# Optimization experiments

Hardware: AMD Instinct MI355X
Metric: run time of the kernel (lower is better)

The kernel has to match this reference:

```python
"""Hybrid bidirectional encoder trunk: DEPTH layers of parallel head groups.

Each layer: RMSNorm -> one combined input projection whose columns are split among
three head groups (A: grouped-query attention with per-head RMS-normalised q/k and
2-D axial rotary over the token grid; B: multi-head latent attention with low-rank
compressed q/kv and a decoupled axial-rotary key shared across heads; C: differential
attention with learned lambda and symmetric ALiBi) -> concatenation over head groups
-> one output projection -> residual add; then RMSNorm -> gated MLP with a centred
depthwise width-3 convolution between up-projection and activation -> residual add.
A final RMSNorm closes the trunk.

Input  x: (BATCH, SEQ, D_MODEL) float32; per-layer weights stacked on a leading DEPTH axis.
Output   : (BATCH, SEQ, D_MODEL).
"""
import math
import jax, jax.numpy as jnp
from jax import lax
import numpy as np

D_MODEL = 1024
BATCH = 8
SEQ = 4096
DEPTH = 2

GRID_W = 64
Q_BLOCK = 128
HEAD_DIM = 64
N_HEADS_A = 8
N_KV_A = 2
N_HEADS_B = 4
MLA_Q_RANK = 192
MLA_KV_RANK = 128
MLA_NOPE = 64
MLA_ROPE = 32
MLA_V = 64
N_HEADS_C = 4
DIFF_QK = 32
DIFF_V = 64
D_FF = 2816
CONV_W = 3
ROPE_BASE = 10000.0
EPS = 1e-6
A_WIDTH = N_HEADS_A * HEAD_DIM + 2 * N_KV_A * HEAD_DIM
B_WIDTH = MLA_Q_RANK + MLA_KV_RANK + MLA_ROPE
C_WIDTH = 2 * N_HEADS_C * 2 * DIFF_QK + N_HEADS_C * DIFF_V
IN_WIDTH = A_WIDTH + B_WIDTH + C_WIDTH
MIX_WIDTH = N_HEADS_A * HEAD_DIM + N_HEADS_B * MLA_V + N_HEADS_C * DIFF_V


def rmsnorm(x, g):
    xf = x.astype(jnp.float32)
    y = xf * lax.rsqrt(jnp.mean(xf * xf, axis=-1, keepdims=True) + EPS)
    return (y * g.astype(jnp.float32)).astype(x.dtype)


def softmax_f32(logits, scale, dtype):
    return jax.nn.softmax(logits.astype(jnp.float32) * scale, axis=-1).astype(dtype)


def axial_rope_tables(rows, cols, dim):
    nf = dim // 4
    inv = ROPE_BASE ** (-jnp.arange(nf, dtype=jnp.float32) / nf)
    ar = rows.astype(jnp.float32)[:, None] * inv
    ac = cols.astype(jnp.float32)[:, None] * inv
    return (jnp.cos(ar), jnp.sin(ar), jnp.cos(ac), jnp.sin(ac))


def _rotate(v, c, s):
    h = v.shape[-1] // 2
    v1, v2 = v[..., :h], v[..., h:]
    return jnp.concatenate([v1 * c - v2 * s, v2 * c + v1 * s], axis=-1)


def apply_axial_rope(x, tabs):
    S = x.shape[1]
    shp = (S,) + (1,) * (x.ndim - 3) + (-1,)
    cr, sr, cc, sc = [t.reshape(shp) for t in tabs]
    xf = x.astype(jnp.float32)
    half = x.shape[-1] // 2
    out = jnp.concatenate([_rotate(xf[..., :half], cr, sr), _rotate(xf[..., half:], cc, sc)], axis=-1)
    return out.astype(x.dtype)


def to_blocks(x):
    B, S = x.shape[:2]
    return jnp.moveaxis(x.reshape((B, S // Q_BLOCK, Q_BLOCK) + x.shape[2:]), 1, 0)


def from_blocks(o):
    nb, B, blk = o.shape[:3]
    return jnp.moveaxis(o, 0, 1).reshape((B, nb * blk) + o.shape[3:])


def gqa_axial_mixer(qa, ka, va, q_gain, k_gain, tabs):
    B, S, _ = qa.shape
    G = N_HEADS_A // N_KV_A
    q = apply_axial_rope(rmsnorm(qa.reshape(B, S, N_HEADS_A, HEAD_DIM), q_gain), tabs)
    k = apply_axial_rope(rmsnorm(ka.reshape(B, S, N_KV_A, HEAD_DIM), k_gain), tabs)
    v = va.reshape(B, S, N_KV_A, HEAD_DIM)
    scale = HEAD_DIM ** -0.5

    def block(qb):
        qg = qb.reshape(qb.shape[0], Q_BLOCK, N_KV_A, G, HEAD_DIM)
        logits = jnp.einsum('bqkgd,bskd->bkgqs', qg, k)
        p = softmax_f32(logits, scale, v.dtype)
        o = jnp.einsum('bkgqs,bskd->bqkgd', p, v)
        return o.reshape(qb.shape[0], Q_BLOCK, N_HEADS_A * HEAD_DIM)

    return from_blocks(lax.map(block, to_blocks(q)))


def mla_mixer(cq, ckv, kr, q_gain, w_uq, kv_gain, w_ukv, tabs):
    B, S, _ = cq.shape
    q = (rmsnorm(cq, q_gain) @ w_uq).reshape(B, S, N_HEADS_B, MLA_NOPE + MLA_ROPE)
    qn = q[..., :MLA_NOPE]
    qr = apply_axial_rope(q[..., MLA_NOPE:], tabs)
    kv = (rmsnorm(ckv, kv_gain) @ w_ukv).reshape(B, S, N_HEADS_B, MLA_NOPE + MLA_V)
    kn, v = kv[..., :MLA_NOPE], kv[..., MLA_NOPE:]
    kr = apply_axial_rope(kr, tabs)
    scale = (MLA_NOPE + MLA_ROPE) ** -0.5

    def block(args):
        qnb, qrb = args
        logits = jnp.einsum('bqhd,bshd->bhqs', qnb, kn) + jnp.einsum('bqhr,bsr->bhqs', qrb, kr)
        p = softmax_f32(logits, scale, v.dtype)
        return jnp.einsum('bhqs,bshe->bqhe', p, v)

    o = from_blocks(lax.map(block, (to_blocks(qn), to_blocks(qr))))
    return o.reshape(B, S, N_HEADS_B * MLA_V)


def diff_alibi_mixer(qc, kc, vc, lq1, lk1, lq2, lk2, subln, lam_init, pos):
    B, S, _ = qc.shape
    q = qc.reshape(B, S, N_HEADS_C, 2, DIFF_QK)
    k = kc.reshape(B, S, N_HEADS_C, 2, DIFF_QK)
    v = vc.reshape(B, S, N_HEADS_C, DIFF_V)
    f32 = jnp.float32
    lam = (jnp.exp(jnp.sum(lq1.astype(f32) * lk1.astype(f32)))
           - jnp.exp(jnp.sum(lq2.astype(f32) * lk2.astype(f32))) + lam_init)
    slopes = 2.0 ** (-8.0 * jnp.arange(1, N_HEADS_C + 1, dtype=f32) / N_HEADS_C)
    scale = DIFF_QK ** -0.5

    def block(args):
        qb, qp = args
        logits = jnp.einsum('bqhid,bshid->bhiqs', qb, k).astype(f32) * scale
        bias = -slopes[:, None, None, None] * jnp.abs(qp[:, None] - pos[None, :])[None, None]
        p = jax.nn.softmax(logits + bias, axis=-1)
        a = (p[:, :, 0] - lam * p[:, :, 1]).astype(v.dtype)
        return jnp.einsum('bhqs,bshe->bqhe', a, v)

    o = from_blocks(lax.map(block, (to_blocks(q), pos.reshape(S // Q_BLOCK, Q_BLOCK))))
    o = rmsnorm(o, subln) * (1.0 - lam_init)
    return o.reshape(B, S, N_HEADS_C * DIFF_V)


def conv_gated_mlp(h, w_up, conv_w, conv_b, w_down):
    u = h @ w_up
    up = jnp.pad(u, ((0, 0), (1, 1), (0, 0)))
    u = up[:, :-2] * conv_w[0] + up[:, 1:-1] * conv_w[1] + up[:, 2:] * conv_w[2] + conv_b
    g, val = u[..., :D_FF], u[..., D_FF:]
    return (jax.nn.silu(g) * val) @ w_down


def setup_inputs(seed: int = 0) -> dict:
    key = jax.random.key(seed)
    ks = jax.random.split(key, 21)

    def nrm(k, shape, scale):
        return scale * jax.random.normal(k, shape, jnp.float32)

    def gain(k, shape):
        return 1.0 + 0.02 * jax.random.normal(k, shape, jnp.float32)

    L = DEPTH
    return dict(
        x=jax.random.normal(ks[0], (BATCH, SEQ, D_MODEL), jnp.float32),
        norm_attn=gain(ks[1], (L, D_MODEL)),
        w_in=nrm(ks[2], (L, D_MODEL, IN_WIDTH), D_MODEL ** -0.5),
        q_norm_a=gain(ks[3], (L, HEAD_DIM)),
        k_norm_a=gain(ks[4], (L, HEAD_DIM)),
        q_a_norm_b=gain(ks[5], (L, MLA_Q_RANK)),
        w_uq_b=nrm(ks[6], (L, MLA_Q_RANK, N_HEADS_B * (MLA_NOPE + MLA_ROPE)), MLA_Q_RANK ** -0.5),
        kv_a_norm_b=gain(ks[7], (L, MLA_KV_RANK)),
        w_ukv_b=nrm(ks[8], (L, MLA_KV_RANK, N_HEADS_B * (MLA_NOPE + MLA_V)), MLA_KV_RANK ** -0.5),
        lambda_q1_c=nrm(ks[9], (L, DIFF_QK), 0.1),
        lambda_k1_c=nrm(ks[10], (L, DIFF_QK), 0.1),
        lambda_q2_c=nrm(ks[11], (L, DIFF_QK), 0.1),
        lambda_k2_c=nrm(ks[12], (L, DIFF_QK), 0.1),
        subln_c=gain(ks[13], (L, DIFF_V)),
        w_out=nrm(ks[14], (L, MIX_WIDTH, D_MODEL), MIX_WIDTH ** -0.5),
        norm_ffn=gain(ks[15], (L, D_MODEL)),
        w_up=nrm(ks[16], (L, D_MODEL, 2 * D_FF), D_MODEL ** -0.5),
        conv_w=nrm(ks[17], (L, CONV_W, 2 * D_FF), CONV_W ** -0.5),
        conv_b=nrm(ks[18], (L, 2 * D_FF), 0.01),
        w_down=nrm(ks[19], (L, D_FF, D_MODEL), D_FF ** -0.5),
        final_norm=gain(ks[20], (D_MODEL,)),
    )


def reference(x, norm_attn, w_in, q_norm_a, k_norm_a, q_a_norm_b, w_uq_b, kv_a_norm_b, w_ukv_b,
              lambda_q1_c, lambda_k1_c, lambda_q2_c, lambda_k2_c, subln_c, w_out,
              norm_ffn, w_up, conv_w, conv_b, w_down, final_norm):
    B, S, _ = x.shape
    ROWS = S // GRID_W
    rows = jnp.repeat(jnp.arange(ROWS, dtype=jnp.int32), GRID_W)
    cols = jnp.tile(jnp.arange(GRID_W, dtype=jnp.int32), ROWS)
    tabs_a = axial_rope_tables(rows, cols, HEAD_DIM)
    tabs_b = axial_rope_tables(rows, cols, MLA_ROPE)
    pos = jnp.arange(S, dtype=jnp.float32)
    sizes = [N_HEADS_A * HEAD_DIM, N_KV_A * HEAD_DIM, N_KV_A * HEAD_DIM,
             MLA_Q_RANK, MLA_KV_RANK, MLA_ROPE,
             N_HEADS_C * 2 * DIFF_QK, N_HEADS_C * 2 * DIFF_QK, N_HEADS_C * DIFF_V]
    splits = [int(c) for c in np.cumsum(sizes)[:-1]]

    for l in range(DEPTH):
        lam_init = 0.8 - 0.6 * math.exp(-0.3 * l)
        h = rmsnorm(x, norm_attn[l])
        z = h @ w_in[l]
        qa, ka, va, cq, ckv, kr, qc, kc, vc = jnp.split(z, splits, axis=-1)
        o_a = gqa_axial_mixer(qa, ka, va, q_norm_a[l], k_norm_a[l], tabs_a)
        o_b = mla_mixer(cq, ckv, kr, q_a_norm_b[l], w_uq_b[l], kv_a_norm_b[l], w_ukv_b[l], tabs_b)
        o_c = diff_alibi_mixer(qc, kc, vc, lambda_q1_c[l], lambda_k1_c[l], lambda_q2_c[l],
                               lambda_k2_c[l], subln_c[l], lam_init, pos)
        x = x + jnp.concatenate([o_a, o_b, o_c], axis=-1) @ w_out[l]
        h = rmsnorm(x, norm_ffn[l])
        x = x + conv_gated_mlp(h, w_up[l], conv_w[l], conv_b[l], w_down[l])

    return rmsnorm(x, final_norm)
```

## Files before the change

### kernel.hip

```cpp
#include <hip/hip_runtime.h>
#include <hip/hip_cooperative_groups.h>
#include <stdint.h>
#include <math.h>
#include <stdio.h>
namespace cg = cooperative_groups;

typedef unsigned short bf16_t;
typedef short bf16x8 __attribute__((ext_vector_type(8)));
typedef short s16x4 __attribute__((ext_vector_type(4)));
typedef float f32x4 __attribute__((ext_vector_type(4)));
typedef float f32x16 __attribute__((ext_vector_type(16)));
typedef unsigned u32x4 __attribute__((ext_vector_type(4)));
typedef unsigned u32x2 __attribute__((ext_vector_type(2)));
typedef __bf16 bf2_t __attribute__((ext_vector_type(2)));
typedef float f32x2 __attribute__((ext_vector_type(2)));
#define DI __device__ __forceinline__

constexpr int M_TOK = 32768, SEQ = 4096, DM = 1024, INW = 1888, INWP = 2048, DFF = 2816, DFF2 = 5632;
constexpr float EPS = 1e-6f;
constexpr float LOG2E = 1.4426950408889634f;
constexpr int NTHR = 512, NWAVE = NTHR / 64;
constexpr int XLD = 1024 + 64, ALD = DFF + 64;

constexpr size_t SZ_WIN = (size_t)2 * INWP * XLD * 2, SZ_WUQ = (size_t)2 * 512 * 192 * 2, SZ_WUKV = (size_t)2 * 512 * 128 * 2,
// ... 64 lines not shown
        ss = wave_sum(ss, lane);
        if (lane < 16) SSX[(size_t)row * 16 + lane] = (lane == 0) ? ss : 0.f;
    }
}
DI void final_norm(float* X, const float* __restrict__ g, const float* SSX, int wv) {
    const int tid_ = tid_opaque(wv);
    const int lane = tid_ & 63, gw = bid_opaque() * NWAVE + (tid_ >> 6), nw = gridDim.x * NWAVE;
    for (int row = gw; row < M_TOK; row += nw) {
        float ss = (lane < 16) ? SSX[(size_t)row * 16 + lane] : 0.f;
        ss = wave_sum(ss, lane);
        const float rstd = rsqrtf(ss * (1.0f / 1024.0f) + EPS);
        f32x4* xr = (f32x4*)(X + (size_t)row * 1024);
#pragma unroll
        for (int i = 0; i < 4; ++i) { const f32x4 gv = ((const f32x4*)g)[lane + 64 * i]; xr[lane + 64 * i] = xr[lane + 64 * i] * rstd * gv; }
    }
}
DI float row_rstd(const float* ssx, int m) {
    const f32x4* pp = (const f32x4*)(ssx + (size_t)m * 16);
    const f32x4 a = (pp[0] + pp[1]) + (pp[2] + pp[3]);
    return rsqrtf(((a[0] + a[1]) + (a[2] + a[3])) * (1.0f / 1024.0f) + EPS);
}

constexpr int GSTR = 128, GOP = 256 * GSTR;
constexpr int SMEM_BYTES = 4 * GOP;
constexpr int SMEM_CONV = 256 * 132 * 4;
constexpr int SMEM_TOTAL = SMEM_CONV > SMEM_BYTES ? SMEM_CONV : SMEM_BYTES;

DI void gemm_mainloop(const bf16_t* __restrict__ Ab, const unsigned (&aoff)[4], const bool (&av)[4], const bf16_t* __restrict__ Bb, unsigned boff, int ldb, int nk, unsigned char* smem, f32x4 (&acc)[8][4], int tid) {
    const int lane = tid & 63, wid = tid >> 6, wr = wid >> 2, wc = wid & 3;
    const int lrow = tid >> 3, lc = tid & 7;
    u32x4 ra[4], rb[4];
#pragma unroll
    for (int i = 0; i < 8; ++i)
#pragma unroll
        for (int j = 0; j < 4; ++j) acc[i][j] = (f32x4){0.f, 0.f, 0.f, 0.f};
    const u32x4 zero4 = {0u, 0u, 0u, 0u};
#define G_LOAD(KT) { _Pragma("unroll") for (int i = 0; i < 4; ++i) { const u32x4 t_ = *(const u32x4*)((const unsigned char*)Ab + (size_t)(aoff[i] + (unsigned)((KT) * 128))); ra[i] = av[i] ? t_ : zero4; rb[i] = *(const u32x4*)((const unsigned char*)Bb + (size_t)(boff + (unsigned)(i * 128 * ldb) + (unsigned)((KT) * 128))); } }
#define G_WRITE(BUF) { int so_ = (BUF) * 2 * GOP + wboff; asm volatile("" : "+v"(so_)); unsigned char* wb_ = smem + so_; _Pragma("unroll") for (int i = 0; i < 4; ++i) { *(u32x4*)(wb_ + i * 64 * GSTR) = ra[i]; *(u32x4*)(wb_ + GOP + i * 64 * GSTR) = rb[i]; } }
    const int wboff = lrow * GSTR + ((lc ^ (lrow & 7)) << 4);
    const int foff = (lane & 15) * GSTR;
    const int fsw[2] = {(((lane >> 4)) ^ (lane & 7)) << 4, (((lane >> 4) + 4) ^ (lane & 7)) << 4};
    G_LOAD(0);
    G_WRITE(0);
    __syncthreads();
    for (int kt = 0; kt < nk; ++kt) {
        { const int kl = (kt + 1 < nk) ? kt + 1 : nk - 1; G_LOAD(kl); }
        const unsigned char* sa = smem + (kt & 1) * 2 * GOP + wr * 128 * GSTR + foff;
        const unsigned char* sb = smem + (kt & 1) * 2 * GOP + GOP + wc * 64 * GSTR + foff;
        int so_ = ((kt + 1) & 1) * 2 * GOP + wboff; asm volatile("" : "+v"(so_));
        unsigned char* wb_ = smem + so_;
#pragma unroll
        for (int kk = 0; kk < 2; ++kk) {
            bf16x8 af[8], bfr[4];
#pragma unroll
            for (int i = 0; i < 4; ++i) bfr[i] = *(const bf16x8*)(sb + i * 16 * GSTR + fsw[kk]);
#pragma unroll
            for (int i = 0; i < 8; ++i) af[i] = *(const bf16x8*)(sa + i * 16 * GSTR + fsw[kk]);
#pragma unroll
            for (int mi = 0; mi < 8; ++mi) {
#pragma unroll
                for (int ni = 0; ni < 4; ++ni) acc[mi][ni] = __builtin_amdgcn_mfma_f32_16x16x32_bf16(bfr[ni], af[mi], acc[mi][ni], 0, 0, 0);
                if (kk == 1) { if (mi < 4) *(u32x4*)(wb_ + mi * 64 * GSTR) = ra[mi]; else *(u32x4*)(wb_ + GOP + (mi - 4) * 64 * GSTR) = rb[mi - 4]; }
            }
        }
        __builtin_amdgcn_sched_group_barrier(0x008, 32, 0);
#pragma unroll
        for (int g = 0; g < 8; ++g) { __builtin_amdgcn_sched_group_barrier(0x008, 4, 0); __builtin_amdgcn_sched_group_barrier(0x200, 1, 0); }
        __syncthreads();
    }
#undef G_LOAD
#undef G_WRITE
}

template <class Epi>
DI void gemm_tile(const bf16_t* __restrict__ A, int lda, const bf16_t* __restrict__ Bt, int ldb, int K, int m0, int n0, unsigned char* smem, const Epi& epi, int wv) {
    const int tid = tid_opaque(wv), lane = tid & 63, wid = tid >> 6, wr = wid >> 2, wc = wid & 3;
    const int lrow = tid >> 3, lc = tid & 7;
    unsigned aoff[4];
    const bool av[4] = {true, true, true, true};
#pragma unroll
    for (int i = 0; i < 4; ++i) aoff[i] = (unsigned)((lrow + 64 * i) * lda + lc * 8) * 2u;
    const unsigned boff = (unsigned)(lrow * ldb + lc * 8) * 2u;
    f32x4 acc[8][4];
    gemm_mainloop(A + (size_t)m0 * lda, aoff, av, Bt + (size_t)n0 * ldb, boff, ldb, K / 64, smem, acc, tid);
    epi(acc, m0 + wr * 128, n0 + wc * 64, lane);
}

template <class Epi>
DI void gemm_phase(const bf16_t* A, int lda, const bf16_t* Bt, int ldb, int K, int Mrows, int Ncols, unsigned char* smem, const Epi& epi, int wv) {
    const int nN = Ncols / 256, nM = Mrows / 256;
    const int bid = bid_opaque(), G = gridDim.x;
    const int xcd = bid & 7, lb = bid >> 3, nlb = G >> 3, mper = nM >> 3, nloc = mper * nN;
    for (int j = lb; j < nloc; j += nlb) {
        const int g = j / (4 * nN), rem = j - g * 4 * nN;
        const int mt = xcd * mper + g * 4 + (rem & 3), nt = rem >> 2;
        gemm_tile(A, lda, Bt, ldb, K, mt * 256, nt * 256, smem, epi, wv);
    }
}

DI float dot4(f32x4 a) { return (a[0] * a[0] + a[1] * a[1]) + (a[2] * a[2] + a[3] * a[3]); }
DI void st4bf(bf16_t* dst, f32x4 v) { u32x2 w; w.x = pk2(v[0], v[1]); w.y = pk2(v[2], v[3]); *(u32x2*)dst = w; }

struct EpiResid2 {
    const float* Xin; float* Xout; bf16_t* XB; float* SSX;
    DI void operator()(const f32x4 (&acc)[8][4], int mb, int nb, int lane) const {
        const int q = lane >> 4;
#pragma unroll
        for (int mi = 0; mi < 8; ++mi) {
            const int m = mb + mi * 16 + (lane & 15);
            float ss = 0.f;
#pragma unroll
            for (int ni = 0; ni < 4; ++ni) {
                const size_t o = (size_t)m * 1024 + nb + ni * 16 + q * 4;
                f32x4 r = *(const f32x4*)(Xin + o);
                r += acc[mi][ni];
                *(f32x4*)(Xout + o) = r;
                st4bf(XB + (size_t)m * XLD + nb + ni * 16 + q * 4, r);
                ss += dot4(r);
            }
            ss += shflx(ss, 16, lane); ss += shflx(ss, 32, lane);
            if (q == 0) SSX[(size_t)m * 16 + (nb >> 6)] = ss;
        }
    }
};

struct EpiInProj {
    const float *ssx, *tab, *gq, *gk;
    bf16_t *QA, *KA, *VA, *CQ, *CKV, *KB, *QC, *KC, *VC;
    float *sscq, *ssckv;
    DI void operator()(const f32x4 (&acc)[8][4], int mb, int nb, int lane) const {
        const int q = lane >> 4, ml = lane & 15;
        const float qsA = 0.125f * LOG2E, qsC = 0.17677669529663687f * LOG2E;
        if (nb < 640) {
            const bool isq = nb < 512;
            const int head = isq ? (nb >> 6) : ((nb - 512) >> 6);
            const float* g = isq ? gq : gk;
            f32x4 gv[4];
#pragma unroll
            for (int ni = 0; ni < 4; ++ni) gv[ni] = *(const f32x4*)(g + ni * 16 + q * 4);
#pragma unroll
            for (int mi = 0; mi < 8; ++mi) {
                const int m = mb + mi * 16 + ml, b = m >> 12, s = m & 4095;
                const float rs = row_rstd(ssx, m);
                f32x4 v[4];
                float ss = 0.f;
#pragma unroll
                for (int ni = 0; ni < 4; ++ni) { v[ni] = acc[mi][ni] * rs; ss += dot4(v[ni]); }
                ss += shflx(ss, 16, lane); ss += shflx(ss, 32, lane);
                const float r2 = rsqrtf(ss * (1.0f / 64.0f) + EPS);
#pragma unroll
                for (int ni = 0; ni < 4; ++ni) v[ni] = v[ni] * r2 * gv[ni];
                const float* tr = tab + (s >> 6) * 16 + q * 4;
                const float* tq = tab + (s & 63) * 16 + q * 4;
                const f32x4 c0 = *(const f32x4*)tr, s0 = *(const f32x4*)(tr + 1024), c1 = *(const f32x4*)tq, s1 = *(const f32x4*)(tq + 1024);
                f32x4 o0 = v[0] * c0 - v[1] * s0, o1 = v[1] * c0 + v[0] * s0, o2 = v[2] * c1 - v[3] * s1, o3 = v[3] * c1 + v[2] * s1;
                bf16_t* dst;
                if (isq) { o0 *= qsA; o1 *= qsA; o2 *= qsA; o3 *= qsA; dst = QA + ((size_t)(b * 8 + head) * SEQ + s) * 64 + q * 4; }
                else dst = KA + ((size_t)(b * 2 + head) * SEQ + s) * 64 + q * 4;
                st4bf(dst, o0); st4bf(dst + 16, o1); st4bf(dst + 32, o2); st4bf(dst + 48, o3);
            }
        } else if (nb < 768) {
            const int head = (nb - 640) >> 6;
#pragma unroll
            for (int mi = 0; mi < 8; ++mi) {
                const int m = mb + mi * 16 + ml, b = m >> 12, s = m & 4095;
                const float rs = row_rstd(ssx, m);
                bf16_t* dst = VA + ((size_t)(b * 2 + head) * SEQ + s) * 64 + q * 4;
#pragma unroll
                for (int ni = 0; ni < 4; ++ni) st4bf(dst + ni * 16, acc[mi][ni] * rs);
            }
        } else {
            const bool sq = nb < 1088;
#pragma unroll
            for (int mi = 0; mi < 8; ++mi) {
                const int m = mb + mi * 16 + ml, b = m >> 12, s = m & 4095;
                const float rs = row_rstd(ssx, m);
                float ss = 0.f;
#pragma unroll
                for (int ni = 0; ni < 4; ++ni) {
                    const int n16 = nb + ni * 16;
                    f32x4 v = acc[mi][ni] * rs;
                    if (n16 < 960) { st4bf(CQ + (size_t)m * 192 + (n16 - 768) + q * 4, v); ss += dot4(v); }
                    else if (n16 < 1088) { st4bf(CKV + (size_t)m * 128 + (n16 - 960) + q * 4, v); ss += dot4(v); }
                    else if (n16 < 1120) {
                        f32x4 pr;
#pragma unroll
                        for (int i = 0; i < 4; ++i) pr[i] = shflx(v[i], 32, lane);
                        const int pos = (n16 >= 1104) ? (s & 63) : (s >> 6);
                        const float* tc = tab + 2048 + pos * 8 + (q & 1) * 4;
                        const f32x4 c = *(const f32x4*)tc, sn = *(const f32x4*)(tc + 512);
                        const f32x4 o = (q < 2) ? (v * c - pr * sn) : (v * c + pr * sn);
#pragma unroll
                        for (int hh = 0; hh < 4; ++hh) st4bf(KB + ((size_t)(b * 4 + hh) * SEQ + s) * 96 + 64 + (n16 - 1088) + q * 4, o);
                    } else if (n16 < 1376) { const int c = n16 - 1120 + q * 4; st4bf(QC + ((size_t)(b * 4 + (c >> 6)) * SEQ + s) * 64 + (c & 63), v * qsC); }
                    else if (n16 < 1632) { const int c = n16 - 1376 + q * 4; st4bf(KC + ((size_t)(b * 4 + (c >> 6)) * SEQ + s) * 64 + (c & 63), v); }
                    else if (n16 < 1888) { const int c = n16 - 1632 + q * 4; st4bf(VC + ((size_t)(b * 4 + (c >> 6)) * SEQ + s) * 64 + (c & 63), v); }
                }
                if (sq) {
                    ss += shflx(ss, 16, lane); ss += shflx(ss, 32, lane);
                    if (q == 0) { if (nb < 960) sscq[(size_t)m * 4 + ((nb - 768) >> 6)] = ss; else ssckv[(size_t)m * 2 + ((nb - 960) >> 6)] = ss; }
                }
            }
        }
    }
};
struct EpiMlaQ {
    bf16_t* QB; const float* tab; const float* sscq; float qscale;
    DI void operator()(const f32x4 (&acc)[8][4], int mb, int nb, int lane) const {
#pragma unroll
        for (int mi = 0; mi < 8; ++mi) {
            const int m = mb + mi * 16 + (lane & 15), q = lane >> 4, b = m >> 12, s = m & 4095;
            const f32x4 sp = *(const f32x4*)(sscq + (size_t)m * 4);
            const float rs = rsqrtf((sp[0] + sp[1] + sp[2]) * (1.0f / 192.0f) + EPS) * qscale;
#pragma unroll
            for (int ni = 0; ni < 4; ++ni) {
                const int nt = nb + ni * 16;
                if (nt >= 384) continue;
                const int head = nt / 96, dt = nt - head * 96;
                f32x4 v = acc[mi][ni] * rs;
                f32x4 pr;
#pragma unroll
                for (int i = 0; i < 4; ++i) pr[i] = shflx(v[i], 32, lane);
                if (dt >= 64) {
                    const int pos = (dt >= 80) ? (s & 63) : (s >> 6);
                    const float* tc = tab + 2048 + pos * 8 + (q & 1) * 4;
                    const f32x4 c = *(const f32x4*)tc, sn = *(const f32x4*)(tc + 512);
                    v = (q < 2) ? (v * c - pr * sn) : (v * c + pr * sn);
                }
                st4bf(QB + ((size_t)(b * 4 + head) * SEQ + s) * 96 + dt + q * 4, v);
            }
        }
    }
};
struct EpiMlaKV {
    bf16_t* KB; bf16_t* VB; const float* ssckv;
    DI void operator()(const f32x4 (&acc)[8][4], int mb, int nb, int lane) const {
#pragma unroll
        for (int mi = 0; mi < 8; ++mi) {
            const int m = mb + mi * 16 + (lane & 15), b = m >> 12, s = m & 4095;
            const f32x2 sp = *(const f32x2*)(ssckv + (size_t)m * 2);
            const float rs = rsqrtf((sp[0] + sp[1]) * (1.0f / 128.0f) + EPS);
#pragma unroll
            for (int ni = 0; ni < 4; ++ni) {
                const int n = nb + ni * 16 + (lane >> 4) * 4;
                const int head = n >> 7, d = n & 127;
                const size_t rowi = (size_t)(b * 4 + head) * SEQ + s;
                if (d < 64) st4bf(KB + rowi * 96 + d, acc[mi][ni] * rs);
                else st4bf(VB + rowi * 64 + (d - 64), acc[mi][ni] * rs);
            }
        }
    }
};

DI void up_conv_tile(const bf16_t* __restrict__ XB, const bf16_t* __restrict__ Wt, const float* __restrict__ ssx, const float* __restrict__ cw, const float* __restrict__ cb,
                     bf16_t* __restrict__ ACT, int b, int jt, int nt, unsigned char* smem, int wv) {
    const int tid = tid_opaque(wv), lane = tid & 63, wid = tid >> 6, wr = wid >> 2, wc = wid & 3;
    const int lrow = tid >> 3, lc = tid & 7;
    const int tbase = jt * 254 - 1;
    unsigned aoff[4];
    bool av[4];
#pragma unroll
    for (int i = 0; i < 4; ++i) {
        const int tl = tbase + lrow + 64 * i;
        av[i] = (unsigned)tl < 4096u;
        const int tc = tl < 0 ? 0 : (tl > 4095 ? 4095 : tl);
        aoff[i] = (unsigned)(tc * XLD + lc * 8) * 2u;
    }
    const unsigned boff = (unsigned)(lrow * XLD + lc * 8) * 2u;
    f32x4 acc[8][4];
    gemm_mainloop(XB + (size_t)b * SEQ * XLD, aoff, av, Wt + (size_t)nt * 256 * XLD, boff, XLD, 16, smem, acc, tid);
    float* T = (float*)smem;
    const int q = lane >> 4, ml = lane & 15;
    float rs[8];
#pragma unroll
    for (int mi = 0; mi < 8; ++mi) {
        const int tl = tbase + wr * 128 + mi * 16 + ml;
        const int tc = tl < 0 ? 0 : (tl > 4095 ? 4095 : tl);
        rs[mi] = row_rstd(ssx, b * SEQ + tc);
    }
#pragma unroll
    for (int h = 0; h < 2; ++h) {
        if ((wc & 1) == h) {
#pragma unroll
            for (int mi = 0; mi < 8; ++mi)
#pragma unroll
                for (int ni = 0; ni < 4; ++ni) *(f32x4*)(T + (wr * 128 + mi * 16 + ml) * 132 + (wc >> 1) * 64 + ni * 16 + q * 4) = acc[mi][ni] * rs[mi];
        }
        __syncthreads();
        {
            const int cq = tid & 15, rg = tid >> 4, ch = nt * 128 + h * 64 + cq * 4;
            const f32x4 wg0 = *(const f32x4*)(cw + ch), wg1 = *(const f32x4*)(cw + DFF2 + ch), wg2 = *(const f32x4*)(cw + 2 * DFF2 + ch), bg = *(const f32x4*)(cb + ch);
            const f32x4 wv0 = *(const f32x4*)(cw + DFF + ch), wv1 = *(const f32x4*)(cw + DFF2 + DFF + ch), wv2 = *(const f32x4*)(cw + 2 * DFF2 + DFF + ch), bv = *(const f32x4*)(cb + DFF + ch);
            const int r0 = rg * 8, rm = r0 > 0 ? r0 - 1 : 0;
            f32x4 gm = *(const f32x4*)(T + rm * 132 + cq * 4), vm = *(const f32x4*)(T + rm * 132 + 64 + cq * 4);
            f32x4 g0 = *(const f32x4*)(T + r0 * 132 + cq * 4), v0 = *(const f32x4*)(T + r0 * 132 + 64 + cq * 4);
#pragma unroll
            for (int rr = 0; rr < 8; ++rr) {
                const int r = r0 + rr, rp = r < 255 ? r + 1 : 255;
                const f32x4 gp = *(const f32x4*)(T + rp * 132 + cq * 4), vp = *(const f32x4*)(T + rp * 132 + 64 + cq * 4);
                const f32x4 gg = wg0 * gm + wg1 * g0 + wg2 * gp + bg;
                const f32x4 vv = wv0 * vm + wv1 * v0 + wv2 * vp + bv;
                f32x4 o;
#pragma unroll
                for (int e = 0; e < 4; ++e) o[e] = gg[e] / (1.0f + __expf(-gg[e])) * vv[e];
                const int tl = tbase + r;
                if (r >= 1 && r <= 254 && tl <= 4095) st4bf(ACT + ((size_t)b * SEQ + tl) * ALD + ch, o);
                gm = g0; g0 = gp; vm = v0; v0 = vp;
            }
        }
        __syncthreads();
    }
}
DI void up_conv_phase(const bf16_t* XB, const bf16_t* Wt, const float* ssx, const float* cw, const float* cb, bf16_t* ACT, unsigned char* smem, int wv) {
    constexpr int NT = DFF / 128, MT = 17;
    const int bid = bid_opaque(), G = gridDim.x;
    const int xcd = bid & 7, lb = bid >> 3, nlb = G >> 3, nloc = MT * NT, full = (MT / 4) * 4 * NT, gs = MT - (MT / 4) * 4;
    for (int j = lb; j < nloc; j += nlb) {
        int jt, nt;
        if (j < full) { const int g = j / (4 * NT), rem = j - g * 4 * NT; jt = g * 4 + (rem & 3); nt = rem >> 2; }
        else { const int j2 = j - full; jt = (MT / 4) * 4 + j2 % gs; nt = j2 / gs; }
        up_conv_tile(XB, Wt, ssx, cw, cb, ACT, xcd, jt, nt, smem, wv);
    }
}

constexpr int ATT_STAGE = 64 * 208 + 8192;

template <int DQK, bool DIFF>
DI void attn_unit(const bf16_t* __restrict__ Qg, const bf16_t* __restrict__ Kg, const bf16_t* __restrict__ Vg, int q0, bf16_t* __restrict__ outp,
                  float slope2, float lam, float outmul, const float* __restrict__ subln, unsigned char* smem, int wv) {
    constexpr int NQT = DIFF ? 2 : 1, KS = DIFF ? 2 : DQK / 16, KSTR = DQK * 2 + 16, CPR = DQK / 8, KCH = (64 * CPR + NTHR - 1) / NTHR, KBYTES = 64 * 208;
    const int tid = tid_opaque(wv), lane = tid & 63, wid = tid >> 6, r = lane & 31, h = lane >> 5;
    const int qrow = q0 + wid * 32 + r;
    bf16x8 qf[NQT][KS];
#pragma unroll
    for (int qt = 0; qt < NQT; ++qt)
#pragma unroll
        for (int ks = 0; ks < KS; ++ks) qf[qt][ks] = *(const bf16x8*)(Qg + (size_t)qrow * DQK + qt * 32 + ks * 16 + h * 8);
    f32x16 O[NQT][2];
    float mrun[NQT], lsum[NQT];
#pragma unroll
    for (int qt = 0; qt < NQT; ++qt) {
        mrun[qt] = 0.f; lsum[qt] = 0.f;
#pragma unroll
        for (int d = 0; d < 2; ++d)
#pragma unroll
            for (int i = 0; i < 16; ++i) O[qt][d][i] = 0.f;
    }
    int koff[KCH], voff;
    bool kval[KCH];
#pragma unroll
    for (int i = 0; i < KCH; ++i) { const int id = tid + NTHR * i, key = id / CPR, c = id % CPR; koff[i] = key * KSTR + c * 16; kval[i] = id < 64 * CPR; }
    { const int key = tid >> 3, c = tid & 7; voff = KBYTES + key * 128 + ((c ^ (((key >> 1) & 1) << 2)) * 16); }
    u32x4 rk[KCH], rv;
#pragma unroll
    for (int i = 0; i < KCH; ++i) if (kval[i]) rk[i] = *(const u32x4*)(Kg + (size_t)(tid + NTHR * i) * 8);
    rv = *(const u32x4*)(Vg + (size_t)tid * 8);
#pragma unroll
    for (int i = 0; i < KCH; ++i) if (kval[i]) *(u32x4*)(smem + koff[i]) = rk[i];
    *(u32x4*)(smem + voff) = rv;
    __syncthreads();
    const int kfo = r * KSTR + h * 16;
    const int qq = (lane >> 2) & 3;
    const int colb0 = ((qq >> 1) & 1) * 64 + 32 * ((lane >> 4) & 1) + 8 * (lane & 3);
    const int vfo0 = KBYTES + (4 * h + qq) * 128 + colb0, vfo1 = KBYTES + (4 * h + qq) * 128 + (colb0 ^ 64);
    const float qpos = (float)qrow;

    for (int kt = 0; kt < SEQ / 64; ++kt) {
        const unsigned char* cur = smem + (kt & 1) * ATT_STAGE;
        const bool more = (kt + 1 < SEQ / 64);
        {
            const int kn = more ? kt + 1 : kt;
#pragma unroll
            for (int i = 0; i < KCH; ++i) if (kval[i]) rk[i] = *(const u32x4*)(Kg + (size_t)kn * 64 * DQK + (size_t)(tid + NTHR * i) * 8);
            rv = *(const u32x4*)(Vg + (size_t)kn * 64 * 64 + (size_t)tid * 8);
        }
#pragma unroll
        for (int qt = 0; qt < NQT; ++qt) {
            bf16x8 pf[2][2];
            f32x16 S[2];
#pragma unroll
            for (int kh = 0; kh < 2; ++kh) {
#pragma unroll
                for (int i = 0; i < 16; ++i) S[kh][i] = 0.f;
#pragma unroll
                for (int ks = 0; ks < KS; ++ks) {
                    const bf16x8 kf = *(const bf16x8*)(cur + kfo + kh * 32 * KSTR + (qt * 32 + ks * 16) * 2);
                    S[kh] = __builtin_amdgcn_mfma_f32_32x32x16_bf16(kf, qf[qt][ks], S[kh], 0, 0, 0);
                }
            }
            if (DIFF) {
                const float d0 = qpos - (float)(kt * 64 + 4 * h);
#pragma unroll
                for (int kh = 0; kh < 2; ++kh)
#pragma unroll
                    for (int i = 0; i < 16; ++i) S[kh][i] -= slope2 * fabsf(d0 - (float)(kh * 32 + (i & 3) + 8 * (i >> 2)));
            }
            float mx = __builtin_elementwise_maximum(S[0][0], S[1][0]);
#pragma unroll
            for (int i = 1; i < 16; ++i) mx = __builtin_elementwise_maximum(mx, __builtin_elementwise_maximum(S[0][i], S[1][i]));
            { const auto sw = __builtin_amdgcn_permlane32_swap(__float_as_uint(mx), __float_as_uint(mx), false, false); mx = __builtin_elementwise_maximum(__uint_as_float(sw[0]), __uint_as_float(sw[1])); }
            const float rel = mx - mrun[qt];
            const bool need = (rel > 8.0f) || (kt == 0 && rel < -8.0f);
            if (__builtin_amdgcn_ballot_w64(need) != 0ull) {
                const float delta = need ? rel : 0.f;
                const float alpha = (kt == 0) ? 1.0f : __builtin_amdgcn_exp2f(-delta);
                mrun[qt] += delta;
                lsum[qt] *= alpha;
#pragma unroll
                for (int d = 0; d < 2; ++d)
#pragma unroll
                    for (int i = 0; i < 16; ++i) O[qt][d][i] *= alpha;
            }
            float ps = 0.f;
            if (__builtin_amdgcn_ballot_w64(mrun[qt] != 0.f) != 0ull) {
#pragma unroll
                for (int kh = 0; kh < 2; ++kh)
#pragma unroll
                    for (int i = 0; i < 16; ++i) { const float pv = __builtin_amdgcn_exp2f(S[kh][i] - mrun[qt]); S[kh][i] = pv; ps += pv; }
            } else {
#pragma unroll
                for (int kh = 0; kh < 2; ++kh)
#pragma unroll
                    for (int i = 0; i < 16; ++i) { const float pv = __builtin_amdgcn_exp2f(S[kh][i]); S[kh][i] = pv; ps += pv; }
            }
            lsum[qt] += ps;
#pragma unroll
            for (int kh = 0; kh < 2; ++kh)
#pragma unroll
                for (int s2 = 0; s2 < 2; ++s2) {
                    u32x4 w;
                    w.x = pk2(S[kh][8 * s2 + 0], S[kh][8 * s2 + 1]); w.y = pk2(S[kh][8 * s2 + 2], S[kh][8 * s2 + 3]);
                    w.z = pk2(S[kh][8 * s2 + 4], S[kh][8 * s2 + 5]); w.w = pk2(S[kh][8 * s2 + 6], S[kh][8 * s2 + 7]);
                    pf[kh][s2] = __builtin_bit_cast(bf16x8, w);
                }
#pragma unroll
            for (int kh = 0; kh < 2; ++kh)
#pragma unroll
                for (int s2 = 0; s2 < 2; ++s2)
#pragma unroll
                    for (int d = 0; d < 2; ++d) {
                        const unsigned char* va = cur + (d ? vfo1 : vfo0) + (kh * 32 + 16 * s2) * 128;
                        const s16x4 lo = __builtin_amdgcn_ds_read_tr16_b64_v4i16((__attribute__((address_space(3))) s16x4*)(va));
                        const s16x4 hi = __builtin_amdgcn_ds_read_tr16_b64_v4i16((__attribute__((address_space(3))) s16x4*)(va + 8 * 128));
                        const bf16x8 vf = __builtin_shufflevector(lo, hi, 0, 1, 2, 3, 4, 5, 6, 7);
                        O[qt][d] = __builtin_amdgcn_mfma_f32_32x32x16_bf16(vf, pf[kh][s2], O[qt][d], 0, 0, 0);
                    }
            if (DIFF) __builtin_amdgcn_sched_barrier(0);
        }
        {
            unsigned char* nx = smem + ((kt + 1) & 1) * ATT_STAGE;
#pragma unroll
            for (int i = 0; i < KCH; ++i) if (kval[i]) *(u32x4*)(nx + koff[i]) = rk[i];
            *(u32x4*)(nx + voff) = rv;
        }
        __syncthreads();
    }
    const int tid2 = tid_opaque(wv), lane2 = tid2 & 63;
    const int h2 = lane2 >> 5;
    float inv[NQT];
#pragma unroll
    for (int qt = 0; qt < NQT; ++qt) { const float lt = lsum[qt] + shflx(lsum[qt], 32, lane2); inv[qt] = 1.0f / lt; }
    float o[2][16];
    if (DIFF) {
        float ss = 0.f;
#pragma unroll
        for (int d = 0; d < 2; ++d)
#pragma unroll
            for (int i = 0; i < 16; ++i) { const float x = O[0][d][i] * inv[0] - lam * (O[NQT - 1][d][i] * inv[NQT - 1]); o[d][i] = x; ss += x * x; }
        ss += shflx(ss, 32, lane2);
        const float rstd = rsqrtf(ss * (1.0f / 64.0f) + EPS) * outmul;
#pragma unroll
        for (int d = 0; d < 2; ++d)
#pragma unroll
            for (int i = 0; i < 16; ++i) o[d][i] *= rstd * subln[d * 32 + (i & 3) + 8 * (i >> 2) + 4 * h2];
    } else {
#pragma unroll
        for (int d = 0; d < 2; ++d)
#pragma unroll
            for (int i = 0; i < 16; ++i) o[d][i] = O[0][d][i] * inv[0];
    }
    const int qrow2 = q0 + (lane2 & 31) + ((tid2 >> 6) << 5);
    bf16_t* orow = outp + (size_t)qrow2 * XLD;
#pragma unroll
    for (int d = 0; d < 2; ++d)
#pragma unroll
        for (int g = 0; g < 4; ++g) {
            u32x2 w; w.x = pk2(o[d][4 * g], o[d][4 * g + 1]); w.y = pk2(o[d][4 * g + 2], o[d][4 * g + 3]);
            *(u32x2*)(orow + d * 32 + 8 * g + 4 * h2) = w;
        }
}

DI void attn_phase(const Params& p, int layer, float lam_init, float outmul, unsigned char* smem, int wv) {
    unsigned char* ws = p.ws;
    const bf16_t *QA = (const bf16_t*)(ws + OFF_QA), *KA = (const bf16_t*)(ws + OFF_KA), *VA = (const bf16_t*)(ws + OFF_VA), *QB = (const bf16_t*)(ws + OFF_QB),
                 *KB = (const bf16_t*)(ws + OFF_KB), *VB = (const bf16_t*)(ws + OFF_VB), *QC = (const bf16_t*)(ws + OFF_QC), *KC = (const bf16_t*)(ws + OFF_KC),
                 *VC = (const bf16_t*)(ws + OFF_VC);
    bf16_t* MIX = (bf16_t*)(ws + OFF_MIX);
    float s1 = 0.f, s2 = 0.f;
    for (int j = 0; j < 32; ++j) { s1 += p.lq1[layer * 32 + j] * p.lk1[layer * 32 + j]; s2 += p.lq2[layer * 32 + j] * p.lk2[layer * 32 + j]; }
    const float lam = __int_as_float(__builtin_amdgcn_readfirstlane(__float_as_int(expf(s1) - expf(s2) + lam_init)));
    for (int v = bid_opaque(); v < 2048; v += gridDim.x) {
        const int base = v & ~255, i = v & 255, j = i >> 3;
        const int u = base + ((i & 7) * 2 + (j >> 4)) * 16 + (j & 15);
        if (u < 512) {
            const int qb = u & 15, hh = (u >> 4) & 3, b = u >> 6;
            const size_t ro = (size_t)(b * 4 + hh) * SEQ * 64;
            const float slope2 = __int_as_float(__builtin_amdgcn_readfirstlane(__float_as_int(exp2f(-2.0f * (float)(hh + 1)) * LOG2E)));
            attn_unit<64, true>(QC + ro, KC + ro, VC + ro, qb * 256, MIX + (size_t)b * SEQ * XLD + 768 + hh * 64, slope2, lam, outmul,
                                p.subln + layer * 64, smem, wv);
        } else if (u < 1024) {
            const int w = u - 512, qb = w & 15, hh = (w >> 4) & 3, b = w >> 6;
            const size_t rq = (size_t)(b * 4 + hh) * SEQ;
            attn_unit<96, false>(QB + rq * 96, KB + rq * 96, VB + rq * 64, qb * 256, MIX + (size_t)b * SEQ * XLD + 512 + hh * 64, 0.f, 0.f, 0.f, nullptr, smem, wv);
        } else {
            const int w = u - 1024, qb = w & 15, hh = (w >> 4) & 7, b = w >> 7;
            const size_t rq = (size_t)(b * 8 + hh) * SEQ, rk = (size_t)(b * 2 + (hh >> 2)) * SEQ;
            attn_unit<64, false>(QA + rq * 64, KA + rk * 64, VA + rk * 64, qb * 256, MIX + (size_t)b * SEQ * XLD + hh * 64, 0.f, 0.f, 0.f, nullptr, smem, wv);
        }
    }
}

__global__ void __launch_bounds__(NTHR, 2) mega(Params p) {
    extern __shared__ __attribute__((aligned(16))) unsigned char smem[];
    cg::grid_group grid = cg::this_grid();
    unsigned char* ws = p.ws;
    const int gtid = blockIdx.x * NTHR + threadIdx.x, gthreads = gridDim.x * NTHR;
    const int wv = __builtin_amdgcn_readfirstlane((int)(threadIdx.x >> 6));
    bf16_t* XB = (bf16_t*)(ws + OFF_XB);
    float* SSX = (float*)(ws + OFF_SSX);
    float* tab = (float*)(ws + OFF_TAB);

    for (int l = 0; l < 2; ++l) {
        prep_weight<false>(p.w_in + (size_t)l * 1024 * INW, p.norm_attn + l * 1024, (bf16_t*)(ws + OFF_WIN) + (size_t)l * INWP * XLD, XLD, 1024, INW, INWP, gtid, gthreads);
        prep_weight<false>(p.w_uq + (size_t)l * 192 * 384, p.qan_b + l * 192, (bf16_t*)(ws + OFF_WUQ) + (size_t)l * 512 * 192, 192, 192, 384, 512, gtid, gthreads);
        prep_weight<false>(p.w_ukv + (size_t)l * 128 * 512, p.kvn_b + l * 128, (bf16_t*)(ws + OFF_WUKV) + (size_t)l * 512 * 128, 128, 128, 512, 512, gtid, gthreads);
        prep_weight<false>(p.w_out + (size_t)l * 1024 * 1024, nullptr, (bf16_t*)(ws + OFF_WOUT) + (size_t)l * 1024 * XLD, XLD, 1024, 1024, 1024, gtid, gthreads);
        prep_weight<true>(p.w_up + (size_t)l * 1024 * DFF2, p.norm_ffn + l * 1024, (bf16_t*)(ws + OFF_WUP) + (size_t)l * DFF2 * XLD, XLD, 1024, DFF2, DFF2, gtid, gthreads);
        prep_weight<false>(p.w_down + (size_t)l * DFF * 1024, nullptr, (bf16_t*)(ws + OFF_WDN) + (size_t)l * 1024 * ALD, ALD, DFF, 1024, 1024, gtid, gthreads);
    }
    for (int idx = gtid; idx < 1024 + 512; idx += gthreads) {
        if (idx < 1024) { const int pos = idx >> 4, f = idx & 15; const float ang = (float)pos * powf(10000.0f, -(float)f / 16.0f); tab[idx] = cosf(ang); tab[1024 + idx] = sinf(ang); }
        else { const int k = idx - 1024, pos = k >> 3, f = k & 7; const float ang = (float)pos * powf(10000.0f, -(float)f / 8.0f); tab[2048 + k] = cosf(ang); tab[2560 + k] = sinf(ang); }
    }
    convert_x(p.x, XB, SSX, wv);
    grid.sync();

    for (int l = 0; l < 2; ++l) {
        const float lam_init = __int_as_float(__builtin_amdgcn_readfirstlane(__float_as_int((l == 0) ? 0.2f : 0.35550906759096984f)));
        const float* xin = (l == 0) ? p.x : p.out;
        gemm_phase(XB, XLD, (const bf16_t*)(ws + OFF_WIN) + (size_t)l * INWP * XLD, XLD, 1024, M_TOK, INWP, smem,
                   EpiInProj{SSX, tab, p.qn_a + l * 64, p.kn_a + l * 64, (bf16_t*)(ws + OFF_QA), (bf16_t*)(ws + OFF_KA), (bf16_t*)(ws + OFF_VA), (bf16_t*)(ws + OFF_CQ),
                             (bf16_t*)(ws + OFF_CKV), (bf16_t*)(ws + OFF_KB), (bf16_t*)(ws + OFF_QC), (bf16_t*)(ws + OFF_KC), (bf16_t*)(ws + OFF_VC),
                             (float*)(ws + OFF_SSCQ), (float*)(ws + OFF_SSCKV)}, wv);
        grid.sync();
        gemm_phase((const bf16_t*)(ws + OFF_CQ), 192, (const bf16_t*)(ws + OFF_WUQ) + (size_t)l * 512 * 192, 192, 192, M_TOK, 512, smem,
                   EpiMlaQ{(bf16_t*)(ws + OFF_QB), tab, (const float*)(ws + OFF_SSCQ), 0.10206207261596575f * LOG2E}, wv);
        gemm_phase((const bf16_t*)(ws + OFF_CKV), 128, (const bf16_t*)(ws + OFF_WUKV) + (size_t)l * 512 * 128, 128, 128, M_TOK, 512, smem,
                   EpiMlaKV{(bf16_t*)(ws + OFF_KB), (bf16_t*)(ws + OFF_VB), (const float*)(ws + OFF_SSCKV)}, wv);
        grid.sync();
        attn_phase(p, l, lam_init, __int_as_float(__builtin_amdgcn_readfirstlane(__float_as_int((l == 0) ? 0.8f : 0.64449093240903016f))), smem, wv);
        grid.sync();
        gemm_phase((const bf16_t*)(ws + OFF_MIX), XLD, (const bf16_t*)(ws + OFF_WOUT) + (size_t)l * 1024 * XLD, XLD, 1024, M_TOK, 1024, smem, EpiResid2{xin, p.out, XB, SSX}, wv);
        grid.sync();
        up_conv_phase(XB, (const bf16_t*)(ws + OFF_WUP) + (size_t)l * DFF2 * XLD, SSX, p.conv_w + (size_t)l * 3 * DFF2, p.conv_b + (size_t)l * DFF2, (bf16_t*)(ws + OFF_ACT), smem, wv);
        grid.sync();
        gemm_phase((const bf16_t*)(ws + OFF_ACT), ALD, (const bf16_t*)(ws + OFF_WDN) + (size_t)l * 1024 * ALD, ALD, DFF, M_TOK, 1024, smem, EpiResid2{p.out, p.out, XB, SSX}, wv);
        grid.sync();
    }
    final_norm(p.out, p.final_norm, SSX, wv);
}

extern "C" void kernel_launch(void* const* d_in, const int* in_sizes, int n_in, void* d_out, int out_size, void* d_ws, size_t ws_size, hipStream_t stream) {
    static int grid_blocks = 0;
    if (!grid_blocks) {
        int dev = 0, cus = 0, per_cu = 0;
        hipGetDevice(&dev);
        hipDeviceGetAttribute(&cus, hipDeviceAttributeMultiprocessorCount, dev);
        hipFuncSetAttribute((const void*)mega, hipFuncAttributeMaxDynamicSharedMemorySize, SMEM_TOTAL);
        hipOccupancyMaxActiveBlocksPerMultiprocessor(&per_cu, mega, NTHR, SMEM_TOTAL);
        if (per_cu > 1) per_cu = 1;
        if (per_cu < 1) per_cu = 1;
        grid_blocks = (cus * per_cu) & ~7;
    }
    Params p{};
    const float** pp = (const float**)&p;
    for (int i = 0; i < 21; ++i) pp[i] = (const float*)d_in[i];
    p.out = (float*)d_out;
    p.ws = (unsigned char*)d_ws;
    void* args[] = {&p};
    hipError_t e = hipLaunchCooperativeKernel((void*)mega, dim3(grid_blocks), dim3(NTHR), args, SMEM_TOTAL, stream);
    if (e != hipSuccess) fprintf(stderr, "cooperative launch failed: %s (grid %d)\n", hipGetErrorString(e), grid_blocks);
}
```

Before: 4.959 ms.

## Deepen attention K/V prefetch to two tiles and hoist LDS fragment reads

Moves the attention inner step into a helper that loads K (and, for non-diff heads, V) fragments from LDS before the MFMAs, separated by a scheduling barrier. The main loop is unrolled by two with two register sets, so global loads for tile kt+2 and kt+3 are issued while the current tile is computed. This aims to hide global and LDS latency behind MFMA work. The SiLU in the conv-MLP now uses hardware exp2 and reciprocal intrinsics. The cost is higher register pressure from the doubled prefetch buffers and preloaded fragments, which could lower occupancy.

After: 4.819 ms. -2.8%, faster.

```diff
diff --git a/kernel.hip b/kernel.hip
--- a/kernel.hip
+++ b/kernel.hip
@@ -390,7 +390,7 @@
                 const f32x4 vv = wv0 * vm + wv1 * v0 + wv2 * vp + bv;
                 f32x4 o;
 #pragma unroll
-                for (int e = 0; e < 4; ++e) o[e] = gg[e] / (1.0f + __expf(-gg[e])) * vv[e];
+                for (int e = 0; e < 4; ++e) o[e] = gg[e] * __builtin_amdgcn_rcpf(1.0f + __builtin_amdgcn_exp2f(-LOG2E * gg[e])) * vv[e];
                 const int tl = tbase + r;
                 if (r >= 1 && r <= 254 && tl <= 4095) st4bf(ACT + ((size_t)b * SEQ + tl) * ALD + ch, o);
                 gm = g0; g0 = gp; vm = v0; v0 = vp;
@@ -414,54 +414,28 @@
 constexpr int ATT_STAGE = 64 * 208 + 8192;
 
 template <int DQK, bool DIFF>
-DI void attn_unit(const bf16_t* __restrict__ Qg, const bf16_t* __restrict__ Kg, const bf16_t* __restrict__ Vg, int q0, bf16_t* __restrict__ outp,
-                  float slope2, float lam, float outmul, const float* __restrict__ subln, unsigned char* smem, int wv) {
-    constexpr int NQT = DIFF ? 2 : 1, KS = DIFF ? 2 : DQK / 16, KSTR = DQK * 2 + 16, CPR = DQK / 8, KCH = (64 * CPR + NTHR - 1) / NTHR, KBYTES = 64 * 208;
-    const int tid = tid_opaque(wv), lane = tid & 63, wid = tid >> 6, r = lane & 31, h = lane >> 5;
-    const int qrow = q0 + wid * 32 + r;
-    bf16x8 qf[NQT][KS];
-#pragma unroll
-    for (int qt = 0; qt < NQT; ++qt)
-#pragma unroll
-        for (int ks = 0; ks < KS; ++ks) qf[qt][ks] = *(const bf16x8*)(Qg + (size_t)qrow * DQK + qt * 32 + ks * 16 + h * 8);
-    f32x16 O[NQT][2];
-    float mrun[NQT], lsum[NQT];
-#pragma unroll
-    for (int qt = 0; qt < NQT; ++qt) {
-        mrun[qt] = 0.f; lsum[qt] = 0.f;
-#pragma unroll
-        for (int d = 0; d < 2; ++d)
-#pragma unroll
-            for (int i = 0; i < 16; ++i) O[qt][d][i] = 0.f;
-    }
-    int koff[KCH], voff;
-    bool kval[KCH];
-#pragma unroll
-    for (int i = 0; i < KCH; ++i) { const int id = tid + NTHR * i, key = id / CPR, c = id % CPR; koff[i] = key * KSTR + c * 16; kval[i] = id < 64 * CPR; }
-    { const int key = tid >> 3, c = tid & 7; voff = KBYTES + key * 128 + ((c ^ (((key >> 1) & 1) << 2)) * 16); }
-    u32x4 rk[KCH], rv;
-#pragma unroll
-    for (int i = 0; i < KCH; ++i) if (kval[i]) rk[i] = *(const u32x4*)(Kg + (size_t)(tid + NTHR * i) * 8);
-    rv = *(const u32x4*)(Vg + (size_t)tid * 8);
-#pragma unroll
-    for (int i = 0; i < KCH; ++i) if (kval[i]) *(u32x4*)(smem + koff[i]) = rk[i];
-    *(u32x4*)(smem + voff) = rv;
-    __syncthreads();
-    const int kfo = r * KSTR + h * 16;
-    const int qq = (lane >> 2) & 3;
-    const int colb0 = ((qq >> 1) & 1) * 64 + 32 * ((lane >> 4) & 1) + 8 * (lane & 3);
-    const int vfo0 = KBYTES + (4 * h + qq) * 128 + colb0, vfo1 = KBYTES + (4 * h + qq) * 128 + (colb0 ^ 64);
-    const float qpos = (float)qrow;
-
-    for (int kt = 0; kt < SEQ / 64; ++kt) {
-        const unsigned char* cur = smem + (kt & 1) * ATT_STAGE;
-        const bool more = (kt + 1 < SEQ / 64);
-        {
-            const int kn = more ? kt + 1 : kt;
-#pragma unroll
-            for (int i = 0; i < KCH; ++i) if (kval[i]) rk[i] = *(const u32x4*)(Kg + (size_t)kn * 64 * DQK + (size_t)(tid + NTHR * i) * 8);
-            rv = *(const u32x4*)(Vg + (size_t)kn * 64 * 64 + (size_t)tid * 8);
-        }
+DI void attn_tile(const unsigned char* cur, int kt, f32x16 (&O)[DIFF ? 2 : 1][2], float (&mrun)[DIFF ? 2 : 1], float (&lsum)[DIFF ? 2 : 1], const bf16x8 (&qf)[DIFF ? 2 : 1][DIFF ? 2 : DQK / 16],
+               int kfo, int vfo0, int vfo1, float qpos, float slope2, int h) {
+    constexpr int NQT = DIFF ? 2 : 1, KS = DIFF ? 2 : DQK / 16, KSTR = DQK * 2 + 16;
+        bf16x8 kfr[2][KS], vfr[2][2][2];
+#pragma unroll
+        for (int kh = 0; kh < 2; ++kh)
+#pragma unroll
+            for (int ks = 0; ks < KS; ++ks) kfr[kh][ks] = *(const bf16x8*)(cur + kfo + kh * 32 * KSTR + (ks * 16) * 2);
+        if (!DIFF) {
+#pragma unroll
+            for (int kh = 0; kh < 2; ++kh)
+#pragma unroll
+                for (int s2 = 0; s2 < 2; ++s2)
+#pragma unroll
+                    for (int d = 0; d < 2; ++d) {
+                        const unsigned char* va = cur + (d ? vfo1 : vfo0) + (kh * 32 + 16 * s2) * 128;
+                        const s16x4 lo = __builtin_amdgcn_ds_read_tr16_b64_v4i16((__attribute__((address_space(3))) s16x4*)(va));
+                        const s16x4 hi = __builtin_amdgcn_ds_read_tr16_b64_v4i16((__attribute__((address_space(3))) s16x4*)(va + 8 * 128));
+                        vfr[kh][s2][d] = __builtin_shufflevector(lo, hi, 0, 1, 2, 3, 4, 5, 6, 7);
+                    }
+        }
+        __builtin_amdgcn_sched_barrier(0);
 #pragma unroll
         for (int qt = 0; qt < NQT; ++qt) {
             bf16x8 pf[2][2];
@@ -471,10 +445,13 @@
 #pragma unroll
                 for (int i = 0; i < 16; ++i) S[kh][i] = 0.f;
 #pragma unroll
-                for (int ks = 0; ks < KS; ++ks) {
-                    const bf16x8 kf = *(const bf16x8*)(cur + kfo + kh * 32 * KSTR + (qt * 32 + ks * 16) * 2);
-                    S[kh] = __builtin_amdgcn_mfma_f32_32x32x16_bf16(kf, qf[qt][ks], S[kh], 0, 0, 0);
-                }
+                for (int ks = 0; ks < KS; ++ks) S[kh] = __builtin_amdgcn_mfma_f32_32x32x16_bf16(kfr[kh][ks], qf[qt][ks], S[kh], 0, 0, 0);
+            }
+            if (DIFF && qt == 0) {
+#pragma unroll
+                for (int kh = 0; kh < 2; ++kh)
+#pragma unroll
+                    for (int ks = 0; ks < KS; ++ks) kfr[kh][ks] = *(const bf16x8*)(cur + kfo + kh * 32 * KSTR + (32 + ks * 16) * 2);
             }
             if (DIFF) {
                 const float d0 = qpos - (float)(kt * 64 + 4 * h);
@@ -527,22 +504,74 @@
                 for (int s2 = 0; s2 < 2; ++s2)
 #pragma unroll
                     for (int d = 0; d < 2; ++d) {
-                        const unsigned char* va = cur + (d ? vfo1 : vfo0) + (kh * 32 + 16 * s2) * 128;
-                        const s16x4 lo = __builtin_amdgcn_ds_read_tr16_b64_v4i16((__attribute__((address_space(3))) s16x4*)(va));
-                        const s16x4 hi = __builtin_amdgcn_ds_read_tr16_b64_v4i16((__attribute__((address_space(3))) s16x4*)(va + 8 * 128));
-                        const bf16x8 vf = __builtin_shufflevector(lo, hi, 0, 1, 2, 3, 4, 5, 6, 7);
-                        O[qt][d] = __builtin_amdgcn_mfma_f32_32x32x16_bf16(vf, pf[kh][s2], O[qt][d], 0, 0, 0);
+                        if (DIFF) {
+                            const unsigned char* va = cur + (d ? vfo1 : vfo0) + (kh * 32 + 16 * s2) * 128;
+                            const s16x4 lo = __builtin_amdgcn_ds_read_tr16_b64_v4i16((__attribute__((address_space(3))) s16x4*)(va));
+                            const s16x4 hi = __builtin_amdgcn_ds_read_tr16_b64_v4i16((__attribute__((address_space(3))) s16x4*)(va + 8 * 128));
+                            vfr[kh][s2][d] = __builtin_shufflevector(lo, hi, 0, 1, 2, 3, 4, 5, 6, 7);
+                        }
+                        O[qt][d] = __builtin_amdgcn_mfma_f32_32x32x16_bf16(vfr[kh][s2][d], pf[kh][s2], O[qt][d], 0, 0, 0);
                     }
             if (DIFF) __builtin_amdgcn_sched_barrier(0);
         }
-        {
-            unsigned char* nx = smem + ((kt + 1) & 1) * ATT_STAGE;
-#pragma unroll
-            for (int i = 0; i < KCH; ++i) if (kval[i]) *(u32x4*)(nx + koff[i]) = rk[i];
-            *(u32x4*)(nx + voff) = rv;
-        }
+}
+
+template <int DQK, bool DIFF>
+DI void attn_unit(const bf16_t* __restrict__ Qg, const bf16_t* __restrict__ Kg, const bf16_t* __restrict__ Vg, int q0, bf16_t* __restrict__ outp,
+                  float slope2, float lam, float outmul, const float* __restrict__ subln, unsigned char* smem, int wv) {
+    constexpr int NQT = DIFF ? 2 : 1, KS = DIFF ? 2 : DQK / 16, KSTR = DQK * 2 + 16, CPR = DQK / 8, KCH = (64 * CPR + NTHR - 1) / NTHR, KBYTES = 64 * 208;
+    const int tid = tid_opaque(wv), lane = tid & 63, wid = tid >> 6, r = lane & 31, h = lane >> 5;
+    const int qrow = q0 + wid * 32 + r;
+    bf16x8 qf[NQT][KS];
+#pragma unroll
+    for (int qt = 0; qt < NQT; ++qt)
+#pragma unroll
+        for (int ks = 0; ks < KS; ++ks) qf[qt][ks] = *(const bf16x8*)(Qg + (size_t)qrow * DQK + qt * 32 + ks * 16 + h * 8);
+    f32x16 O[NQT][2];
+    float mrun[NQT], lsum[NQT];
+#pragma unroll
+    for (int qt = 0; qt < NQT; ++qt) {
+        mrun[qt] = 0.f; lsum[qt] = 0.f;
+#pragma unroll
+        for (int d = 0; d < 2; ++d)
+#pragma unroll
+            for (int i = 0; i < 16; ++i) O[qt][d][i] = 0.f;
+    }
+    int koff[KCH], voff;
+    bool kval[KCH];
+#pragma unroll
+    for (int i = 0; i < KCH; ++i) { const int id = tid + NTHR * i, key = id / CPR, c = id % CPR; koff[i] = key * KSTR + c * 16; kval[i] = id < 64 * CPR; }
+    { const int key = tid >> 3, c = tid & 7; voff = KBYTES + key * 128 + ((c ^ (((key >> 1) & 1) << 2)) * 16); }
+    u32x4 rk[KCH], rv;
+#pragma unroll
+    for (int i = 0; i < KCH; ++i) if (kval[i]) rk[i] = *(const u32x4*)(Kg + (size_t)(tid + NTHR * i) * 8);
+    rv = *(const u32x4*)(Vg + (size_t)tid * 8);
+#pragma unroll
+    for (int i = 0; i < KCH; ++i) if (kval[i]) *(u32x4*)(smem + koff[i]) = rk[i];
+    *(u32x4*)(smem + voff) = rv;
+    __syncthreads();
+    const int kfo = r * KSTR + h * 16;
+    const int qq = (lane >> 2) & 3;
+    const int colb0 = ((qq >> 1) & 1) * 64 + 32 * ((lane >> 4) & 1) + 8 * (lane & 3);
+    const int vfo0 = KBYTES + (4 * h + qq) * 128 + colb0, vfo1 = KBYTES + (4 * h + qq) * 128 + (colb0 ^ 64);
+    const float qpos = (float)qrow;
+
+    u32x4 rk2[KCH], rv2;
+#define AT_LOAD(RK, RV, T) { const int tn_ = (T) < SEQ / 64 ? (T) : SEQ / 64 - 1; _Pragma("unroll") for (int i = 0; i < KCH; ++i) RK[i] = *(const u32x4*)(Kg + (size_t)tn_ * 64 * DQK + (size_t)(kval[i] ? tid + NTHR * i : tid) * 8);     RV = *(const u32x4*)(Vg + (size_t)tn_ * 64 * 64 + (size_t)tid * 8); }
+#define AT_WRITE(RK, RV, SO) { _Pragma("unroll") for (int i = 0; i < KCH; ++i) if (kval[i]) *(u32x4*)(smem + (SO) + koff[i]) = RK[i]; *(u32x4*)(smem + (SO) + voff) = RV; }
+    AT_LOAD(rk2, rv2, 1);
+    for (int kt = 0; kt < SEQ / 64; kt += 2) {
+        AT_LOAD(rk, rv, kt + 2);
+        attn_tile<DQK, DIFF>(smem, kt, O, mrun, lsum, qf, kfo, vfo0, vfo1, qpos, slope2, h);
+        AT_WRITE(rk2, rv2, ATT_STAGE);
         __syncthreads();
-    }
+        AT_LOAD(rk2, rv2, kt + 3);
+        attn_tile<DQK, DIFF>(smem + ATT_STAGE, kt + 1, O, mrun, lsum, qf, kfo, vfo0, vfo1, qpos, slope2, h);
+        AT_WRITE(rk, rv, 0);
+        __syncthreads();
+    }
+#undef AT_LOAD
+#undef AT_WRITE
     const int tid2 = tid_opaque(wv), lane2 = tid2 & 63;
     const int h2 = lane2 >> 5;
     float inv[NQT];
```
